# Kernel optimization log

Measured on AMD Instinct MI355X. Metric: run time of the kernel, lower is better.

Reference implementation:

```python
"""Hybrid bidirectional encoder block (Hymba-style parallel head groups).

Each layer: RMSNorm -> one combined input projection whose columns are split into
  (a) a Fourier channel group (FNet-style real part of a 2-D DFT over positions x
      channels, per channel group, followed by a per-group linear map), and
  (b) a LongNet-style dilated sliding-window attention group (q/k/v heads; every head
      evaluates the (window, dilation) pairs (128,1), (512,4), (2048,16) symmetrically
      around the query with strided key gathers and ALiBi distance penalties; branch
      outputs are merged weighted by their softmax denominators);
  the two group outputs are concatenated and sent through ONE output projection, then
  added to the residual. Then RMSNorm -> squared-ReLU MLP -> residual add.
A final RMSNorm is applied after the last layer.

Inputs:  x (BATCH, SEQ, D_MODEL) float32 plus per-layer parameters stacked over DEPTH.
Output:  (BATCH, SEQ, D_MODEL).
"""
import jax, jax.numpy as jnp
from jax import lax
import numpy as np

D_MODEL = 2048
BATCH = 4
SEQ = 4096
DEPTH = 1

MIX_WIDTH = D_MODEL
FOURIER_WIDTH = MIX_WIDTH // 2
N_FOURIER_GROUPS = 4
FOURIER_GROUP_DIM = FOURIER_WIDTH // N_FOURIER_GROUPS
ATTN_WIDTH = MIX_WIDTH - FOURIER_WIDTH
HEAD_DIM = 128
N_HEADS = ATTN_WIDTH // HEAD_DIM
WINDOW_DILATIONS = ((128, 1), (512, 4), (2048, 16))
D_FF = 4 * D_MODEL
IN_WIDTH = FOURIER_WIDTH + 3 * ATTN_WIDTH
RMS_EPS = 1e-6


def _rmsnorm(x, g):
    xf = x.astype(jnp.float32)
    inv = lax.rsqrt(jnp.mean(xf * xf, axis=-1, keepdims=True) + RMS_EPS)
    return (xf * inv * g.astype(jnp.float32)).astype(x.dtype)


def _alibi_slopes(n_heads):
    return jnp.asarray(2.0 ** (-8.0 * (np.arange(n_heads) + 1) / n_heads), dtype=jnp.float32)


def _dilated_branch(q, k, v, slopes, dilation, radius):
    """Symmetric dilated sliding window: query t attends t + j*dilation, |j| <= radius.
    Keys are gathered by stride via residue classes (positions r + dilation*m), then a
    banded block window of radius `radius` runs over m.
    q,k,v: (B,H,S,Dh). Returns o (B,H,S,Dh) normalised, row max (B,H,S), denom (B,H,S)."""
    B, H, S, Dh = q.shape
    M = S // dilation
    blk = radius
    nb = -(-M // blk)
    Mp = nb * blk

    def to_classes(t):
        return t.reshape(B, H, M, dilation, Dh).transpose(0, 1, 3, 2, 4)

    pad0 = ((0, 0), (0, 0), (0, 0))
    qc = jnp.pad(to_classes(q), pad0 + ((0, Mp - M), (0, 0))).reshape(B, H, dilation, nb, blk, Dh)
    kc = jnp.pad(to_classes(k), pad0 + ((blk, Mp - M + blk), (0, 0))).reshape(B, H, dilation, nb + 2, blk, Dh)
    vc = jnp.pad(to_classes(v), pad0 + ((blk, Mp - M + blk), (0, 0))).reshape(B, H, dilation, nb + 2, blk, Dh)
    kw = jnp.concatenate([kc[:, :, :, :-2], kc[:, :, :, 1:-1], kc[:, :, :, 2:]], axis=4)
    vw = jnp.concatenate([vc[:, :, :, :-2], vc[:, :, :, 1:-1], vc[:, :, :, 2:]], axis=4)

    mq = jnp.arange(nb)[:, None, None] * blk + jnp.arange(blk)[None, :, None]
    mk = jnp.arange(nb)[:, None, None] * blk - blk + jnp.arange(3 * blk)[None, None, :]
    rel = mk - mq
    valid = (jnp.abs(rel) <= radius) & (mk >= 0) & (mk < M)
    dist = (dilation * jnp.abs(rel)).astype(jnp.float32)

    s = jnp.einsum('bhrnqd,bhrnkd->bhrnqk', qc, kw).astype(jnp.float32)
    s = s - slopes[None, :, None, None, None, None] * dist
    s = jnp.where(valid, s, -jnp.inf)
    mx = jnp.max(s, axis=-1, keepdims=True)
    p = jnp.exp(s - mx)
    den = jnp.sum(p, axis=-1)
    o = jnp.einsum('bhrnqk,bhrnkd->bhrnqd', p.astype(v.dtype), vw).astype(jnp.float32) / den[..., None]

    def from_classes(t):
        tail = t.shape[5:]
        t = t.reshape((B, H, dilation, Mp) + tail)[:, :, :, :M]
        t = jnp.moveaxis(t, 2, 3)
        return t.reshape((B, H, S) + tail)

    return from_classes(o), from_classes(mx[..., 0]), from_classes(den)


def _dilated_attention(q, k, v):
    """Mixture of dilations, merged by softmax denominators. q,k,v: (B,H,S,Dh)."""
    slopes = _alibi_slopes(q.shape[1])
    outs, maxes, dens = [], [], []
    for window, dil in WINDOW_DILATIONS:
        o, m, d = _dilated_branch(q, k, v, slopes, dil, (window // 2) // dil)
        outs.append(o); maxes.append(m); dens.append(d)
    mx = jnp.stack(maxes)
    w = jnp.stack(dens) * jnp.exp(mx - jnp.max(mx, axis=0, keepdims=True))
    o = jnp.sum(w[..., None] * jnp.stack(outs), axis=0) / jnp.sum(w, axis=0)[..., None]
    return o


def _fourier_mix(u, w_f):
    """u: (B,S,FOURIER_WIDTH). Per channel group: Re(DFT2 over (positions, group channels)),
    orthonormal scaling, then per-group linear map."""
    B, S, _ = u.shape
    ug = u.reshape(B, S, N_FOURIER_GROUPS, FOURIER_GROUP_DIM).astype(jnp.float32)
    re = jnp.fft.fft2(ug, axes=(1, 3), norm="ortho").real.astype(u.dtype)
    y = jnp.einsum('bsgc,gce->bsge', re, w_f)
    return y.reshape(B, S, FOURIER_WIDTH)


def setup_inputs(seed: int = 0) -> dict:
    key = jax.random.key(seed)
    ks = jax.random.split(key, 10)
    f32 = jnp.float32
    x = jax.random.normal(ks[0], (BATCH, SEQ, D_MODEL), f32)
    norm_mix_g = 1.0 + 0.02 * jax.random.normal(ks[1], (DEPTH, D_MODEL), f32)
    w_in = jax.random.normal(ks[2], (DEPTH, D_MODEL, IN_WIDTH), f32) * D_MODEL ** -0.5
    w_fourier = jax.random.normal(ks[3], (DEPTH, N_FOURIER_GROUPS, FOURIER_GROUP_DIM, FOURIER_GROUP_DIM), f32) * FOURIER_GROUP_DIM ** -0.5
    w_out = jax.random.normal(ks[4], (DEPTH, MIX_WIDTH, D_MODEL), f32) * MIX_WIDTH ** -0.5
    norm_mlp_g = 1.0 + 0.02 * jax.random.normal(ks[5], (DEPTH, D_MODEL), f32)
    w_up = jax.random.normal(ks[6], (DEPTH, D_MODEL, D_FF), f32) * D_MODEL ** -0.5
    w_down = jax.random.normal(ks[7], (DEPTH, D_FF, D_MODEL), f32) * D_FF ** -0.5
    norm_final_g = 1.0 + 0.02 * jax.random.normal(ks[8], (D_MODEL,), f32)
    return {"x": x, "norm_mix_g": norm_mix_g, "w_in": w_in, "w_fourier": w_fourier,
            "w_out": w_out, "norm_mlp_g": norm_mlp_g, "w_up": w_up, "w_down": w_down,
            "norm_final_g": norm_final_g}


def reference(x, norm_mix_g, w_in, w_fourier, w_out, norm_mlp_g, w_up, w_down, norm_final_g):
    B, S, _ = x.shape
    h = x
    for layer in range(DEPTH):
        u = _rmsnorm(h, norm_mix_g[layer])
        proj = jnp.einsum('bsd,de->bse', u, w_in[layer])
        u_f = proj[..., :FOURIER_WIDTH]
        qkv = proj[..., FOURIER_WIDTH:].reshape(B, S, 3, N_HEADS, HEAD_DIM)
        q = jnp.transpose(qkv[:, :, 0], (0, 2, 1, 3)) * (HEAD_DIM ** -0.5)
        k = jnp.transpose(qkv[:, :, 1], (0, 2, 1, 3))
        v = jnp.transpose(qkv[:, :, 2], (0, 2, 1, 3))
        y_f = _fourier_mix(u_f, w_fourier[layer])
        y_a = _dilated_attention(q, k, v).astype(h.dtype)
        y_a = jnp.transpose(y_a, (0, 2, 1, 3)).reshape(B, S, ATTN_WIDTH)
        y = jnp.concatenate([y_f, y_a], axis=-1)
        h = h + jnp.einsum('bse,ed->bsd', y, w_out[layer])
        u = _rmsnorm(h, norm_mlp_g[layer])
        a = jnp.einsum('bsd,df->bsf', u, w_up[layer])
        a = jnp.square(jax.nn.relu(a))
        h = h + jnp.einsum('bsf,fd->bsd', a, w_down[layer])
    return _rmsnorm(h, norm_final_g)
```

## Files before the change

kernel.hip:

```cpp
#include <hip/hip_runtime.h>
#include <cstdio>
#include <cstdint>

constexpr int NB = 4, SEQ = 4096, DM = 2048, T = NB * SEQ, DFF = 8192;
constexpr int NH = 8;
constexpr float EPS = 1e-6f;
constexpr float LOG2E = 1.4426950408889634f;
constexpr float QSCALE = 0.08838834764831845f * LOG2E;

namespace pg8 {
#define PG8_LAS __attribute__((address_space(3)))
#define PG8_GAS __attribute__((address_space(1)))
__device__ __forceinline__ unsigned lane_id_fresh() { unsigned m = ~0u; asm volatile("" : "+s"(m)); return __builtin_amdgcn_mbcnt_hi(m, __builtin_amdgcn_mbcnt_lo(m, 0u)); }
typedef unsigned short bf16_t;
typedef short bf16x8 __attribute__((ext_vector_type(8)));
typedef float f32x4 __attribute__((ext_vector_type(4)));
typedef unsigned u32x4 __attribute__((ext_vector_type(4)));
typedef unsigned u32x2 __attribute__((ext_vector_type(2)));
constexpr int BM = 256, BK = 64, HALF = 128, HTB = HALF * BK * 2  , STAGE_BYTES = 8 * HTB, NXCD = 8, WGM = 4;

__host__ __device__ __forceinline__ int lds_byte(int r, int c) { const int st = (r >> 4) * 2 + (c >> 5), rr = r & 15, cc = c & 31, ob = rr * 64 + cc * 2; return st * 1024 + (ob ^ (((ob >> 9) & 1) << 5)); }
__host__ __device__ __forceinline__ void stage_rc(int b, int& R, int& C) { const int st = b / 1024, sb = b % 1024, swz = sb ^ (((sb >> 9) & 1) << 5); R = (st >> 1) * 16 + swz / 64; C = (st & 1) * 32 + (swz % 64) / 2; }
__host__ __device__ __forceinline__ int perm32(int rho) { const int n = rho >> 4, i = rho & 15; return 8 * (i >> 2) + 4 * n + (i & 3); }

// ... 112 lines not shown
                if (fq == 0) atomicAdd(ssq + r, s); }
    }
};
struct EpiResB {
    static constexpr bool PERM = true, AFTER_DRAIN = false;
    bf16_t* hb; float* ssq; int ldc;
    __device__ __forceinline__ void operator()(const f32x4 (&acc)[2][2][4][2], const Unit& u, int wr, int wc, int fr, int fq) const {
        { int l_ = (int)lane_id_fresh(); asm volatile("" : "+v"(l_)); fr = l_ & 15; fq = l_ >> 4; }
        const int row0 = u.pm * BM + wr * 64 + fr, col0 = u.pn * BM + wc * 32 + 8 * fq;
        u32x4 bv[2][4][2];
#pragma unroll
        for (int ai = 0; ai < 2; ++ai)
#pragma unroll
            for (int m = 0; m < 4; ++m) { const size_t off = (size_t)(row0 + ai * HALF + m * 16) * ldc + col0;
#pragma unroll
                for (int bj = 0; bj < 2; ++bj) bv[ai][m][bj] = *(const u32x4*)(hb + off + bj * HALF); }
#pragma unroll
        for (int ai = 0; ai < 2; ++ai)
#pragma unroll
            for (int m = 0; m < 4; ++m) { const int r = row0 + ai * HALF + m * 16; const size_t off = (size_t)r * ldc + col0; float s = 0.f;
#pragma unroll
                for (int bj = 0; bj < 2; ++bj) { const u32x4 b = bv[ai][m][bj];
                    f32x4 o0, o1;
                    o0[0] = __builtin_bit_cast(float, b.x << 16) + acc[ai][bj][m][0][0]; o0[1] = __builtin_bit_cast(float, b.x & 0xffff0000u) + acc[ai][bj][m][0][1];
                    o0[2] = __builtin_bit_cast(float, b.y << 16) + acc[ai][bj][m][0][2]; o0[3] = __builtin_bit_cast(float, b.y & 0xffff0000u) + acc[ai][bj][m][0][3];
                    o1[0] = __builtin_bit_cast(float, b.z << 16) + acc[ai][bj][m][1][0]; o1[1] = __builtin_bit_cast(float, b.z & 0xffff0000u) + acc[ai][bj][m][1][1];
                    o1[2] = __builtin_bit_cast(float, b.w << 16) + acc[ai][bj][m][1][2]; o1[3] = __builtin_bit_cast(float, b.w & 0xffff0000u) + acc[ai][bj][m][1][3];
                    s += ((o0[0] * o0[0] + o0[1] * o0[1]) + (o0[2] * o0[2] + o0[3] * o0[3])) + ((o1[0] * o1[0] + o1[1] * o1[1]) + (o1[2] * o1[2] + o1[3] * o1[3]));
                    u32x4 w; w.x = cvt_pk_bf16(o0[0], o0[1]); w.y = cvt_pk_bf16(o0[2], o0[3]); w.z = cvt_pk_bf16(o1[0], o1[1]); w.w = cvt_pk_bf16(o1[2], o1[3]);
                    *(u32x4*)(hb + off + bj * HALF) = w; }
                s += __shfl_xor(s, 16); s += __shfl_xor(s, 32);
                if (fq == 0) atomicAdd(ssq + r, s); }
    }
};
struct OneUnit {
    Unit u;
    __device__ __forceinline__ bool next(int i, Unit& o) const { if (i) return false; o = u; return true; }
    __device__ __forceinline__ void a_ready(const Unit&) const {}
    __device__ __forceinline__ void done(const Unit&) const {}
};
struct EpiDft1 {
    static constexpr bool PERM = true, AFTER_DRAIN = true;
    bf16_t* Tp; PG8_LAS unsigned char* lds;
    __device__ __forceinline__ void operator()(const f32x4 (&acc)[2][2][4][2], const Unit& u, int wr, int wc, int, int) const {
        int l_ = (int)lane_id_fresh(); asm volatile("" : "+v"(l_));
        const int fr = l_ & 15, fq = l_ >> 4;
        const int s1p = fr, kg = fq, part = kg >> 1, s1b = 8 * (kg & 1);
        bf16x8 bre, bim;
#pragma unroll
        for (int j = 0; j < 8; ++j) { const float ang = (float)(((s1b + j) * s1p) & 15) * (1.0f / 16.0f); const float c = __builtin_amdgcn_cosf(ang), sn = __builtin_amdgcn_sinf(ang);
            const float vre = part == 0 ? c : -sn, vim = part == 0 ? -sn : -c;
            bre[j] = (short)(cvt_pk_bf16(vre, 0.f) & 0xffffu); bim[j] = (short)(cvt_pk_bf16(vim, 0.f) & 0xffffu); }
        const int q = u.pn & 15, b = u.pn >> 4;
        float tc[4], ts[4];
#pragma unroll
        for (int i = 0; i < 4; ++i) { const float ang = (float)((q * 16 + 4 * kg + i) * s1p) * (1.0f / 4096.0f); tc[i] = __builtin_amdgcn_cosf(ang); ts[i] = __builtin_amdgcn_sinf(ang); }
        asm volatile("s_waitcnt vmcnt(0)" ::: "memory"); __builtin_amdgcn_s_barrier();
#pragma unroll
        for (int ai = 0; ai < 2; ++ai)
#pragma unroll
            for (int m = 0; m < 4; ++m) { const int R = ai * HALF + wr * 64 + m * 16 + fr;
#pragma unroll
                for (int bj = 0; bj < 2; ++bj) { const int c = 16 * bj + 4 * wc + fq, slot = ((c >> 1) + 16 * (c & 1)) ^ fr;
                    const f32x4 v0 = acc[ai][bj][m][0], v1 = acc[ai][bj][m][1];
                    u32x4 w; w.x = cvt_pk_bf16(v0[0], v0[1]); w.y = cvt_pk_bf16(v0[2], v0[3]); w.z = cvt_pk_bf16(v1[0], v1[1]); w.w = cvt_pk_bf16(v1[2], v1[3]);
                    *(PG8_LAS u32x4*)(lds + R * 512 + slot * 16) = w; } }
        asm volatile("s_waitcnt lgkmcnt(0)" ::: "memory"); __builtin_amdgcn_s_barrier();
        const int nl0 = (wr * 4 + wc) * 16;
        bf16_t* tout = Tp + (((size_t)b * 1024 + u.pm * 128 + nl0) * 16 + s1p) * 512 + q * 32 + 8 * kg;
        const int rdslot = s1p + 16 * (kg & 1);
#pragma unroll 4
        for (int j = 0; j < 16; ++j) { const int R = 2 * (nl0 + j) + part;
            const bf16x8 av = *(const PG8_LAS bf16x8*)(lds + R * 512 + ((rdslot ^ (R & 15)) * 16));
            const f32x4 z4 = {0.f, 0.f, 0.f, 0.f};
            const f32x4 cre = __builtin_amdgcn_mfma_f32_16x16x32_bf16(av, bre, z4, 0, 0, 0), cim = __builtin_amdgcn_mfma_f32_16x16x32_bf16(av, bim, z4, 0, 0, 0);
            u32x4 w;
            w.x = cvt_pk_bf16(cre[0] * tc[0] + cim[0] * ts[0], cim[0] * tc[0] - cre[0] * ts[0]); w.y = cvt_pk_bf16(cre[1] * tc[1] + cim[1] * ts[1], cim[1] * tc[1] - cre[1] * ts[1]);
            w.z = cvt_pk_bf16(cre[2] * tc[2] + cim[2] * ts[2], cim[2] * tc[2] - cre[2] * ts[2]); w.w = cvt_pk_bf16(cre[3] * tc[3] + cim[3] * ts[3], cim[3] * tc[3] - cre[3] * ts[3]);
            *(u32x4*)(tout + (size_t)j * 16 * 512) = w; }
    }
};
struct EpiResOut {
    static constexpr bool PERM = true, AFTER_DRAIN = false;
    const bf16_t* hb; float* ssq; float* out; const float* gf; unsigned* cnt; unsigned* tmo; int ldc; unsigned need;
    __device__ __forceinline__ void operator()(f32x4 (&acc)[2][2][4][2], const Unit& u, int wr, int wc, int fr, int fq) const {
        int l_ = (int)lane_id_fresh(); asm volatile("" : "+v"(l_)); fr = l_ & 15; fq = l_ >> 4;
        const int row0 = u.pm * BM + wr * 64 + fr, col0 = u.pn * BM + wc * 32 + 8 * fq;
        {
            u32x4 bv[2][4][2];
#pragma unroll
            for (int ai = 0; ai < 2; ++ai)
#pragma unroll
                for (int m = 0; m < 4; ++m) { const size_t off = (size_t)(row0 + ai * HALF + m * 16) * ldc + col0;
#pragma unroll
                    for (int bj = 0; bj < 2; ++bj) bv[ai][m][bj] = __builtin_nontemporal_load((const u32x4*)(hb + off + bj * HALF)); }
#pragma unroll
            for (int ai = 0; ai < 2; ++ai)
#pragma unroll
                for (int m = 0; m < 4; ++m) { const int r = row0 + ai * HALF + m * 16; float s = 0.f;
#pragma unroll
                    for (int bj = 0; bj < 2; ++bj) { const u32x4 b = bv[ai][m][bj];
                        f32x4 o0 = acc[ai][bj][m][0], o1 = acc[ai][bj][m][1];
                        o0[0] += __builtin_bit_cast(float, b.x << 16); o0[1] += __builtin_bit_cast(float, b.x & 0xffff0000u);
                        o0[2] += __builtin_bit_cast(float, b.y << 16); o0[3] += __builtin_bit_cast(float, b.y & 0xffff0000u);
                        o1[0] += __builtin_bit_cast(float, b.z << 16); o1[1] += __builtin_bit_cast(float, b.z & 0xffff0000u);
                        o1[2] += __builtin_bit_cast(float, b.w << 16); o1[3] += __builtin_bit_cast(float, b.w & 0xffff0000u);
                        s += ((o0[0] * o0[0] + o0[1] * o0[1]) + (o0[2] * o0[2] + o0[3] * o0[3])) + ((o1[0] * o1[0] + o1[1] * o1[1]) + (o1[2] * o1[2] + o1[3] * o1[3]));
                        acc[ai][bj][m][0] = o0; acc[ai][bj][m][1] = o1; }
                    s += __shfl_xor(s, 16); s += __shfl_xor(s, 32);
                    if (fq == 0) atomicAdd(ssq + r, s); }
        }
        asm volatile("s_waitcnt vmcnt(0)" ::: "memory");
        unsigned* c = cnt + (u.pm * 2 + wr) * 16;
        if (l_ == 0) (void)__hip_atomic_fetch_add(c, 1u, __ATOMIC_RELAXED, __HIP_MEMORY_SCOPE_AGENT);
        f32x4 gv[2][2];
#pragma unroll
        for (int bj = 0; bj < 2; ++bj)
#pragma unroll
            for (int n = 0; n < 2; ++n) gv[bj][n] = *(const f32x4*)(gf + col0 + bj * HALF + 4 * n);
        { unsigned sp = 0u;
          while (__hip_atomic_load(c, __ATOMIC_RELAXED, __HIP_MEMORY_SCOPE_AGENT) < need) { __builtin_amdgcn_s_sleep(1);
              if ((++sp & 255u) == 0u) { if (__hip_atomic_load(tmo, __ATOMIC_RELAXED, __HIP_MEMORY_SCOPE_AGENT)) break; if (sp > (1u << 20)) { atomicAdd(tmo, 1u); break; } } } }
        float iv[2][4];
#pragma unroll
        for (int ai = 0; ai < 2; ++ai)
#pragma unroll
            for (int m = 0; m < 4; ++m) iv[ai][m] = __hip_atomic_load(ssq + row0 + ai * HALF + m * 16, __ATOMIC_RELAXED, __HIP_MEMORY_SCOPE_AGENT);
#pragma unroll
        for (int ai = 0; ai < 2; ++ai)
#pragma unroll
            for (int m = 0; m < 4; ++m) { const float inv = __builtin_amdgcn_rsqf(iv[ai][m] * (1.0f / DM) + EPS); float* rowp = out + (size_t)(row0 + ai * HALF + m * 16) * ldc + col0;
#pragma unroll
                for (int bj = 0; bj < 2; ++bj) { *(f32x4*)(rowp + bj * HALF) = acc[ai][bj][m][0] * inv * gv[bj][0]; *(f32x4*)(rowp + bj * HALF + 4) = acc[ai][bj][m][1] * inv * gv[bj][1]; } }
    }
};
struct EpiY {
    static constexpr bool PERM = true, AFTER_DRAIN = false;
    bf16_t* O; int ldc;
    __device__ __forceinline__ void operator()(const f32x4 (&acc)[2][2][4][2], const Unit& u, int wr, int wc, int fr, int fq) const {
        { int l_ = (int)lane_id_fresh(); asm volatile("" : "+v"(l_)); fr = l_ & 15; fq = l_ >> 4; }
        const int rl0 = wr * 64 + fr, col0 = u.pn * BM + wc * 32 + 8 * fq; const int tok0 = (u.pm >> 4) * 4096 + (u.pm & 15);
#pragma unroll
        for (int ai = 0; ai < 2; ++ai)
#pragma unroll
            for (int m = 0; m < 4; ++m) { const int rl = rl0 + ai * HALF + m * 16; bf16_t* rowp = O + (size_t)(tok0 + 16 * rl) * ldc + col0;
#pragma unroll
                for (int bj = 0; bj < 2; ++bj) { const f32x4 v0 = acc[ai][bj][m][0], v1 = acc[ai][bj][m][1];
                    u32x4 w; w.x = cvt_pk_bf16(v0[0], v0[1]); w.y = cvt_pk_bf16(v0[2], v0[3]); w.z = cvt_pk_bf16(v1[0], v1[1]); w.w = cvt_pk_bf16(v1[2], v1[3]);
                    *(u32x4*)(rowp + bj * HALF) = w; } }
    }
};

typedef int v4i_t __attribute__((ext_vector_type(4)));
template <class Epi, class Sched, class Addr, bool ALIGN_EPI, int TSW = 0>
__device__ __forceinline__ void gemm_phase(PG8_LAS unsigned char* lds, const int K, const Addr g, const Sched& S, const Epi& E, const int wid  ) {
    int lane_ = (int)lane_id_fresh(); asm volatile("" : "+v"(lane_));
    const int lane = lane_, tid = wid * 64 + lane, wr = wid >> 2, wc = wid & 3, fr = lane & 15, fq = lane >> 4;
    const int nt = K / BK;
    unsigned voffA[2], voffB[2];
#pragma unroll
    for (int i = 0; i < 2; ++i) { int R, C; stage_rc(tid * 16 + i * 8192, R, C); const int Rb = Epi::PERM ? ((R & ~31) + perm32(R & 31)) : R;
        voffA[i] = g.voffA(R, C); voffB[i] = g.voffB(Rb, C); }
    const size_t kstep = (size_t)(BK * 2);
    const size_t hstepA = g.hA(), hstepB = g.hB();
    const unsigned ldsw = (unsigned)wid * 1024u;
    const int aoff = lds_byte(wr * 64 + fr, fq * 8), boff = lds_byte(wc * 32 + fr, fq * 8);
#define PG8_SA(b, h) (((b) * 2 + (h)) * HTB)
#define PG8_SB(b, h) ((4 + (b) * 2 + (h)) * HTB)
#define PG8_STAGE(bufoff, gbase, voff) do { _Pragma("unroll") for (int _i = 0; _i < 2; ++_i) { unsigned _vo = (voff)[_i]; asm volatile("" : "+v"(_vo)); \
        __builtin_amdgcn_global_load_lds((const PG8_GAS unsigned*)((const PG8_GAS char*)(gbase) + _vo), (PG8_LAS unsigned*)(lds + (bufoff) + ldsw + _i * 8192), 16, 0, 0); } } while (0)
#define PG8_LDA(dst, b, h) do { _Pragma("unroll") for (int m = 0; m < 4; ++m) _Pragma("unroll") for (int k = 0; k < 2; ++k) dst[m][k] = *(const PG8_LAS bf16x8*)(lds + PG8_SA(b, h) + aoff + m * 2048 + k * 1024); } while (0)
#define PG8_LDB(dst, b, h) do { _Pragma("unroll") for (int n = 0; n < 2; ++n) _Pragma("unroll") for (int k = 0; k < 2; ++k) dst[n][k] = *(const PG8_LAS bf16x8*)(lds + PG8_SB(b, h) + boff + n * 2048 + k * 1024); } while (0)
#define PG8_MMA(ai, bj, At, Bt) do { __builtin_amdgcn_s_setprio(1); _Pragma("unroll") for (int m = 0; m < 4; ++m) _Pragma("unroll") for (int n = 0; n < 2; ++n) _Pragma("unroll") for (int k = 0; k < 2; ++k) \
        acc[ai][bj][m][n] = __builtin_amdgcn_mfma_f32_16x16x32_bf16(Bt[n][k], At[m][k], acc[ai][bj][m][n], 0, 0, 0); __builtin_amdgcn_s_setprio(0); } while (0)
#define PG8_CAT(x, y) __builtin_shufflevector(__builtin_bit_cast(v4i_t, x), __builtin_bit_cast(v4i_t, y), 0, 1, 2, 3, 4, 5, 6, 7)
#define PG8_MMA8(ai, bj, At, Bt) do { __builtin_amdgcn_s_setprio(1); _Pragma("unroll") for (int m = 0; m < 4; ++m) _Pragma("unroll") for (int n = 0; n < 2; ++n) \
        acc[ai][bj][m][n] = __builtin_amdgcn_mfma_scale_f32_16x16x128_f8f6f4(PG8_CAT(Bt[n][0], Bt[n][1]), PG8_CAT(At[m][0], At[m][1]), acc[ai][bj][m][n], 0, 0, 0, 0, 0, 0); __builtin_amdgcn_s_setprio(0); } while (0)
#define PG8_WAIT_V(n) asm volatile("s_waitcnt vmcnt(" #n ")" ::: "memory")
#define PG8_WAIT_L(n) asm volatile("s_waitcnt lgkmcnt(" #n ")" ::: "memory")
#define PG8_BAR __builtin_amdgcn_s_barrier()
#define PG8_SCHED __builtin_amdgcn_sched_barrier(0)
    Unit cur, nxt; int ui = 0;
    if (!S.next(0, cur)) return;
    f32x4 acc[2][2][4][2];
#pragma unroll
    for (int a = 0; a < 2; ++a)
#pragma unroll
        for (int b = 0; b < 2; ++b)
#pragma unroll
            for (int m = 0; m < 4; ++m)
#pragma unroll
                for (int n = 0; n < 2; ++n) acc[a][b][m][n] = (f32x4){0.f, 0.f, 0.f, 0.f};
    bf16x8 At[4][2], B0[2][2], B1[2][2];
    const char* cA = g.a(cur); const char* cB = g.b(cur);
    S.a_ready(cur);
    PG8_STAGE(PG8_SB(0, 0), cB, voffB); PG8_STAGE(PG8_SB(0, 1), cB + hstepB, voffB); PG8_STAGE(PG8_SA(0, 0), cA, voffA); PG8_STAGE(PG8_SA(0, 1), cA + hstepA, voffA);
    if (wr == 1) PG8_BAR;
    PG8_WAIT_V(2); PG8_BAR;
    PG8_STAGE(PG8_SB(1, 0), cB + kstep, voffB); PG8_STAGE(PG8_SA(1, 0), cA + kstep, voffA); PG8_STAGE(PG8_SB(1, 1), cB + hstepB + kstep, voffB);
    PG8_WAIT_V(6); PG8_BAR;
    for (;;) {
        const bool has_next = S.next(ui + 1, nxt);
        const char* nA = has_next ? g.a(nxt) : cA;
        const char* nB = has_next ? g.b(nxt) : cB;
#define PG8_BODY(MM) \
            const bool last = (t == nt - 2); \
            const char* a1 = cA + (size_t)(t + 1) * kstep; \
            const char* a2 = last ? nA : cA + (size_t)(t + 2) * kstep; const char* b2 = last ? nB : cB + (size_t)(t + 2) * kstep; \
            const char* a3 = a2 + kstep; const char* b3 = b2 + kstep; \
            if (last && has_next) S.a_ready(nxt); \
            PG8_LDB(B0, 0, 0); PG8_LDB(B1, 0, 1); PG8_SCHED; PG8_LDA(At, 0, 0); PG8_STAGE(PG8_SA(1, 1), a1 + hstepA, voffA); \
            PG8_WAIT_V(8); PG8_WAIT_L(0); PG8_BAR; MM(0, 0, At, B0); MM(0, 1, At, B1); PG8_BAR; PG8_SCHED; \
            PG8_LDA(At, 0, 1); PG8_STAGE(PG8_SB(0, 0), b2, voffB); PG8_STAGE(PG8_SB(0, 1), b2 + hstepB, voffB); PG8_STAGE(PG8_SA(0, 0), a2, voffA); \
            PG8_WAIT_V(8); PG8_WAIT_L(0); PG8_BAR; MM(1, 0, At, B0); MM(1, 1, At, B1); PG8_BAR; PG8_SCHED; \
            PG8_LDB(B0, 1, 0); PG8_LDB(B1, 1, 1); PG8_SCHED; PG8_LDA(At, 1, 0); PG8_STAGE(PG8_SA(0, 1), a2 + hstepA, voffA); \
            PG8_WAIT_V(8); PG8_WAIT_L(0); PG8_BAR; MM(0, 0, At, B0); MM(0, 1, At, B1); PG8_BAR; PG8_SCHED; \
            PG8_LDA(At, 1, 1); PG8_STAGE(PG8_SB(1, 0), b3, voffB); PG8_STAGE(PG8_SB(1, 1), b3 + hstepB, voffB); PG8_STAGE(PG8_SA(1, 0), a3, voffA); \
            PG8_WAIT_V(8); PG8_WAIT_L(0); PG8_BAR; MM(1, 0, At, B0); MM(1, 1, At, B1); PG8_BAR; PG8_SCHED;
        { const int tmid = (TSW > 0 && TSW < nt) ? TSW : nt;
          _Pragma("unroll 1") for (int t = 0; t < tmid; t += 2) { PG8_BODY(PG8_MMA) }
          if constexpr (TSW > 0) { _Pragma("unroll 1") for (int t = tmid; t < nt; t += 2) { PG8_BODY(PG8_MMA8) } } }
#undef PG8_BODY
        if constexpr (ALIGN_EPI) { if (wr == 0) PG8_BAR; }
        E(acc, cur, wr, wc, 0, 0); S.done(cur);
        if (!has_next) break;
#pragma unroll
        for (int a = 0; a < 2; ++a)
#pragma unroll
            for (int b = 0; b < 2; ++b)
#pragma unroll
                for (int m = 0; m < 4; ++m)
#pragma unroll
                    for (int n = 0; n < 2; ++n) acc[a][b][m][n] = (f32x4){0.f, 0.f, 0.f, 0.f};
        cur = nxt; cA = nA; cB = nB; ++ui;
        if constexpr (ALIGN_EPI) { if (wr == 1) PG8_BAR; }
    }
    if constexpr (!Epi::AFTER_DRAIN) PG8_WAIT_V(0);
    if constexpr (!ALIGN_EPI) { if (wr == 0) PG8_BAR; }
    PG8_BAR;
#undef PG8_SA
#undef PG8_SB
#undef PG8_STAGE
#undef PG8_LDA
#undef PG8_LDB
#undef PG8_MMA
#undef PG8_MMA8
#undef PG8_CAT
#undef PG8_WAIT_V
#undef PG8_WAIT_L
#undef PG8_BAR
#undef PG8_SCHED
}
}

typedef unsigned short bf16_t;
typedef short bf16x8 __attribute__((ext_vector_type(8)));
typedef float f32x4 __attribute__((ext_vector_type(4)));
typedef unsigned v4u __attribute__((ext_vector_type(4)));
#define GAS __attribute__((address_space(1)))
#define LAS __attribute__((address_space(3)))
using pg8::lane_id_fresh;
constexpr int NWAVES = 8;
constexpr int WGM_F = 16, WGM_Q = 8, WGM_O = 1, WGM_U = 4, WGM_D = 4;

constexpr size_t MiB = 1u << 20;
constexpr size_t WS_CTL = 0, CTL_ZERO_BYTES = 1 * MiB;
constexpr int CW_BAR = 4096;
constexpr int CW_EXCH = 16384;
constexpr size_t WS_SSQ1 = 256 * 1024;
constexpr size_t WS_SSQ2 = 384 * 1024;
constexpr size_t WS_INV0 = 1 * MiB;
constexpr size_t WS_TRIG2 = 3 * MiB;
constexpr size_t WS_ABT  = 2 * MiB;
constexpr size_t WS_WINT = 4 * MiB;
constexpr size_t WS_WO   = 28 * MiB;
constexpr size_t WS_WUP  = 36 * MiB;
constexpr size_t WS_WD   = 68 * MiB;
constexpr size_t WS_H1B  = 100 * MiB;
constexpr size_t WS_XB   = 164 * MiB;
constexpr size_t WS_Y    = 324 * MiB;
constexpr size_t WS_Q    = 228 * MiB;
constexpr size_t WS_ZT   = 388 * MiB;
constexpr size_t WS_A    = 324 * MiB;
constexpr size_t WS_END  = 452 * MiB;
static_assert(WS_SSQ2 + (size_t)T * 4 <= CTL_ZERO_BYTES, "ssq inside the memset region");

constexpr int RING_BYTES = 131072;
constexpr int LDSCTL_OFF = RING_BYTES, MISC_OFF = LDSCTL_OFF + 320;
constexpr int LDS_BYTES = 147456;

#define LDS_WAIT() asm volatile("s_waitcnt lgkmcnt(0)" ::: "memory")
__device__ __forceinline__ unsigned f2bf(float f) { unsigned u = __builtin_bit_cast(unsigned, f); return (u + 0x7fffu + ((u >> 16) & 1u)) >> 16; }
__device__ __forceinline__ unsigned pk2(float lo, float hi) { return f2bf(lo) | (f2bf(hi) << 16); }
__device__ __forceinline__ float bf2f(unsigned v) { return __builtin_bit_cast(float, v << 16); }
__device__ __forceinline__ float wave_sum(float v) {
#pragma unroll
    for (int o = 1; o < 64; o <<= 1) v += __shfl_xor(v, o);
    return v;
}
__device__ __forceinline__ float wave_max(float v) {
#pragma unroll
    for (int o = 1; o < 64; o <<= 1) v = fmaxf(v, __shfl_xor(v, o));
    return v;
}

#define XB_TMO      128
#define XB_XCNT(j)  (256  + 64 * (j))
#define XB_XSUB(j)  (1280 + 64 * (j))
#define XB_XGEN(j)  (2304 + 64 * (j))
#define XB_TOP      3328
#define XB_TOPGEN   3392
#define XCD_BAR_WORDS 3456
#define XB_SPIN_CAP (1u << 20)
__device__ __forceinline__ unsigned xb_ld(unsigned* p)              { return __hip_atomic_load(p, __ATOMIC_RELAXED, __HIP_MEMORY_SCOPE_AGENT); }
__device__ __forceinline__ unsigned xb_add(unsigned* p, unsigned v) { return __hip_atomic_fetch_add(p, v, __ATOMIC_RELAXED, __HIP_MEMORY_SCOPE_AGENT); }
__device__ __forceinline__ unsigned xb_xcc_id() { return (unsigned)__builtin_amdgcn_s_getreg((3 << 11) | 20) & 0xFu; }
#define XB_SPIN(cond, bar) do { unsigned _sp = 0; while (cond) { __builtin_amdgcn_s_sleep(1); \
    if ((++_sp & 255u) == 0u) { if (xb_ld(&(bar)[XB_TMO])) break; if (_sp > XB_SPIN_CAP) { atomicAdd(&(bar)[XB_TMO], 1u); break; } } } } while (0)
struct XcdBarrier { unsigned* bar; unsigned x; volatile LAS unsigned* st; };
__device__ __forceinline__ XcdBarrier xcd_barrier_post(unsigned* bar, volatile LAS unsigned* st) {
    XcdBarrier b; b.bar = bar; b.x = xb_xcc_id(); b.st = st;
    if (threadIdx.x == 0) (void)xb_add(&bar[XB_XCNT(b.x)], 1u);
    return b;
}
__device__ __forceinline__ void xcd_barrier_complete(unsigned* bar, unsigned x, unsigned& nloc, unsigned& nx) {
    const unsigned G = gridDim.x * gridDim.y * gridDim.z;
    unsigned sum, cnt, mine, sp = 0u;
    for (;;) {
        sum = 0u; cnt = 0u; mine = 0u;
#pragma unroll
        for (unsigned j = 0; j < 16; ++j) { const unsigned c = xb_ld(&bar[XB_XCNT(j)]); sum += c; cnt += (c > 0u) ? 1u : 0u; mine = (j == x) ? c : mine; }
        if (sum == G) break;
        __builtin_amdgcn_s_sleep(1);
        if ((++sp & 255u) == 0u) { if (xb_ld(&bar[XB_TMO])) break; if (sp > XB_SPIN_CAP) { atomicAdd(&bar[XB_TMO], 1u); break; } }
    }
    nloc = mine > 0u ? mine : 1u; nx = cnt > 0u ? cnt : 1u;
}
__device__ __forceinline__ void xcd_barrier(const XcdBarrier& b, const int wave) {
    asm volatile("s_waitcnt vmcnt(0)" ::: "memory");
    __syncthreads();
    if (wave == 0 && lane_id_fresh() == 0u) {
        unsigned* bar = b.bar;
        __builtin_amdgcn_s_waitcnt(0);
        unsigned nloc = b.st[0], nx = b.st[1];
        if (nloc == 0u) { xcd_barrier_complete(bar, b.x, nloc, nx); b.st[0] = nloc; b.st[1] = nx; }
        const unsigned old = xb_add(&bar[XB_XSUB(b.x)], 1u);
        const unsigned gen = old / nloc;
        if (old + 1u == (gen + 1u) * nloc) {
            __builtin_amdgcn_fence(__ATOMIC_RELEASE, "agent");
            asm volatile("s_waitcnt vmcnt(0)" ::: "memory");
            const unsigned og = xb_add(&bar[XB_TOP], 1u);
            const unsigned tg = og / nx;
            if (og + 1u == (tg + 1u) * nx) xb_add(&bar[XB_TOPGEN], 1u);
            else XB_SPIN(xb_ld(&bar[XB_TOPGEN]) == tg, bar);
            __builtin_amdgcn_fence(__ATOMIC_ACQUIRE, "agent");
            xb_add(&bar[XB_XGEN(b.x)], 1u);
            asm volatile("s_waitcnt vmcnt(0)" ::: "memory");
        } else {
            XB_SPIN(xb_ld(&bar[XB_XGEN(b.x)]) == gen, bar);
            __builtin_amdgcn_fence(__ATOMIC_ACQUIRE, "agent");
            asm volatile("s_waitcnt vmcnt(0)" ::: "memory");
        }
    }
    __syncthreads();
}

__device__ __forceinline__ void p0_transpose_item(const float* W, int ldw, int col_off, int K, int N, const float* rs, bf16_t* WT, LAS float* scr, int item, int lane) {
    const int nblk = N / 32, kb = item / nblk, nb = item % nblk, k0 = 64 * kb, n0 = 32 * nb;
    const int r8 = lane >> 3, c4 = (lane & 7) * 4;
    f32x4 v[8]; float sc[8];
#pragma unroll
    for (int i = 0; i < 8; ++i) { const int kk = 8 * i + r8; v[i] = __builtin_nontemporal_load((const GAS f32x4*)(W + (size_t)(k0 + kk) * ldw + col_off + n0 + c4)); sc[i] = rs ? rs[k0 + kk] : 1.0f; }
#pragma unroll
    for (int i = 0; i < 8; ++i) { LAS float* d = scr + (8 * i + r8) * 33 + c4; d[0] = v[i].x * sc[i]; d[1] = v[i].y * sc[i]; d[2] = v[i].z * sc[i]; d[3] = v[i].w * sc[i]; }
    LDS_WAIT();
    const int c = lane & 7;
// ... 334 lines not shown
    const int vwave = (G % 8 == 0) ? (int)(((blockIdx.x & 7) * (G >> 3) + (blockIdx.x >> 3)) * NWAVES + wave) : gw;
    {
        LAS unsigned char* wl = lds + wave * 16384;
        int lna = (int)lane_id_fresh(); asm volatile("" : "+v"(lna));
        constexpr int NU = NB * NH * 256;
#define AT_DEC_AB(U_, QP, KP, VP, TQ, DL, SL, PP, MP) do { const int pr_ = (U_) >> 8, sl_ = (U_) & 255, h_ = pr_ & 7; const size_t hb_ = (size_t)(pr_ >> 3) * SEQ * 1024 + h_ * 128; \
            const size_t hm_ = (size_t)pr_ * SEQ * 128; QP = qkv + hm_; KP = qkv + (size_t)T * 1024 + hm_ / 2; VP = qkv + (size_t)2 * T * 1024 + hm_ / 2; const float s2_ = exp2f(-(float)(h_ + 1)) * LOG2E; \
            if (sl_ < 128) { DL = 16; TQ = 512 * (sl_ >> 4) + (sl_ & 15); PP = part0 + hm_; MP = mlb0 + (size_t)pr_ * SEQ * 2; } \
            else { const int s_ = sl_ - 128; DL = 4; TQ = 128 * (s_ >> 2) + (s_ & 3); PP = part1 + hm_; MP = mlb1 + (size_t)pr_ * SEQ * 2; } SL = s2_ * (float)DL; } while (0)
        int U = vwave;
        if (U < NU) {
            const bf16_t *cq, *ck, *cv, *nq, *nk, *nv; bf16_t *cp, *np_; float *cm, *nm; int ctq, cdl, ntq = 0, ndl = 1; float csl, nsl = 0.f;
            AT_DEC_AB(U, cq, ck, cv, ctq, cdl, csl, cp, cm);
            nq = cq; nk = ck; nv = cv; np_ = cp; nm = cm;
            bf16x8 qr[8];
            at_unit_prologue(wl, qr, cq, ck, cv, ctq, cdl, lna);
#pragma unroll 1
            for (;;) {
                const int Un = U + NGW; const bool hn = Un < NU;
                if (hn) AT_DEC_AB(Un, nq, nk, nv, ntq, ndl, nsl, np_, nm);
                attn_unit(false, hn, wl, cq, ck, cv, ctq, cdl, csl, qr, nq, nk, nv, ntq, ndl, cp, cm, nullptr, nullptr, nullptr, nullptr, nullptr, lna);
                if (!hn) break;
                U = Un; cq = nq; ck = nk; cv = nv; ctq = ntq; cdl = ndl; csl = nsl; cp = np_; cm = nm;
            }
        }
#undef AT_DEC_AB
    }
    xcd_barrier(bar, wave);

    {
        LAS unsigned char* wl = lds + wave * 16384;
        int lna = (int)lane_id_fresh(); asm volatile("" : "+v"(lna));
        constexpr int NU = NB * NH * 128;
#define AT_DEC_C(U_, QP, KP, VP, TQ, SL, P0, P1, M0, M1, YP) do { const int pr_ = (U_) >> 7, h_ = pr_ & 7, b_ = pr_ >> 3; const size_t hb_ = (size_t)b_ * SEQ * 1024 + h_ * 128; \
            const size_t hm_ = (size_t)pr_ * SEQ * 128; QP = qkv + hm_; KP = qkv + (size_t)T * 1024 + hm_ / 2; VP = qkv + (size_t)2 * T * 1024 + hm_ / 2; SL = exp2f(-(float)(h_ + 1)) * LOG2E; TQ = 32 * ((U_) & 127); \
            P0 = part0 + hm_; P1 = part1 + hm_; M0 = mlb0 + (size_t)pr_ * SEQ * 2; M1 = mlb1 + (size_t)pr_ * SEQ * 2; YP = (bf16_t*)((unsigned char*)y + (size_t)b_ * SEQ * 3072 + 2048 + h_ * 128); } while (0)
        int U = vwave;
        if (U < NU) {
            const bf16_t *cq, *ck, *cv, *nq, *nk, *nv, *c0, *c1, *n0, *n1; const float *cm0, *cm1, *nm0, *nm1; bf16_t *cy, *ny; int ctq, ntq = 0; float csl, nsl = 0.f;
            AT_DEC_C(U, cq, ck, cv, ctq, csl, c0, c1, cm0, cm1, cy);
            nq = cq; nk = ck; nv = cv; n0 = c0; n1 = c1; nm0 = cm0; nm1 = cm1; ny = cy;
            bf16x8 qr[8];
            at_unit_prologue(wl, qr, cq, ck, cv, ctq, 1, lna);
#pragma unroll 1
            for (;;) {
                const int Un = U + NGW; const bool hn = Un < NU;
                if (hn) AT_DEC_C(Un, nq, nk, nv, ntq, nsl, n0, n1, nm0, nm1, ny);
                attn_unit(true, hn, wl, cq, ck, cv, ctq, 1, csl, qr, nq, nk, nv, ntq, 1, nullptr, nullptr, c0, c1, cm0, cm1, cy, lna);
                if (!hn) break;
                U = Un; cq = nq; ck = nk; cv = nv; ctq = ntq; csl = nsl; c0 = n0; c1 = n1; cm0 = nm0; cm1 = nm1; cy = ny;
            }
        }
#undef AT_DEC_C
        asm volatile("s_waitcnt vmcnt(0)" ::: "memory");
        __syncthreads();
    }

    {
        pg8::AddrF2 g{trig2, zt}; pg8::StaticOrder S; S.init(64 * 256, 1024, G, (int)blockIdx.x);
        pg8::EpiY E{y, 1536};
        pg8::gemm_phase<pg8::EpiY, pg8::StaticOrder, pg8::AddrF2, true>(lds, 512, g, S, E, wave);
    }
    xcd_barrier(bar, wave);

    {
        pg8::AddrStd g{y, wo, 1536, 1536, 30, 0u}; pg8::StaticOrder S; S.init(T, 2048, G, (int)blockIdx.x, WGM_O);
        pg8::EpiResXb E{xb, h1b, ssq1, 2048, 1.0f / 32.0f};
        pg8::gemm_phase<pg8::EpiResXb, pg8::StaticOrder, pg8::AddrStd, true, 16>(lds, 1536, g, S, E, wave);
    }
    xcd_barrier(bar, wave);

    const bool fuse7 = G >= (T / 2 / 256) * (DM / 256);
    for (int half = 0; half < 2; ++half) {
        const size_t roff = (size_t)half * (T / 2);
        bf16_t* const ab = (fuse7 && half) ? (bf16_t*)(ws + WS_XB) : abuf;
        {
            pg8::AddrStd g{h1b + roff * DM, wup, 2048, 2048, 30, 0u}; pg8::StaticOrder S; S.init(T / 2, DFF, G, (int)blockIdx.x, WGM_U);
            pg8::EpiB<2, 2, false> E{ab, DFF, ssq1 + roff, nullptr, 0, 0, 1.f};
            pg8::gemm_phase<pg8::EpiB<2, 2, false>, pg8::StaticOrder, pg8::AddrStd, true>(lds, 2048, g, S, E, wave);
        }
        xcd_barrier(bar, wave);
        if (fuse7) {
            pg8::AddrStd g{ab, wd, DFF, DFF, 30, 0u}; pg8::StaticOrder S; S.init(T / 2, 2048, G, (int)blockIdx.x, WGM_D);
            pg8::EpiResOut E{h1b + roff * DM, ssq2 + roff, out + roff * DM, g_fin, (unsigned*)(ws + WS_CTL) + CW_EXCH + half * 1024, (unsigned*)(ws + WS_CTL) + CW_BAR + XB_TMO, 2048, 32u};
            pg8::gemm_phase<pg8::EpiResOut, pg8::StaticOrder, pg8::AddrStd, true>(lds, DFF, g, S, E, wave);
        } else {
            pg8::AddrStd g{abuf, wd, DFF, DFF, 30, 0u}; pg8::StaticOrder S; S.init(T / 2, 2048, G, (int)blockIdx.x, WGM_D);
            pg8::EpiResB E{h1b + roff * DM, ssq2 + roff, 2048};
            pg8::gemm_phase<pg8::EpiResB, pg8::StaticOrder, pg8::AddrStd, true>(lds, DFF, g, S, E, wave);
            xcd_barrier(bar, wave);
        }
    }
    if (fuse7) return;

    const int lane7 = (int)lane_id_fresh();
    for (int m = gw; m < T; m += NGW) {
        const GAS v4u* hr = (const GAS v4u*)(h1b + (size_t)m * DM) + lane7; GAS f32x4* xr = (GAS f32x4*)(out + (size_t)m * DM) + 2 * lane7; const GAS f32x4* gr = (const GAS f32x4*)g_fin + 2 * lane7;
        const float inv = 1.0f / sqrtf(ssq2[m] * (1.0f / DM) + EPS);
#pragma unroll
        for (int j = 0; j < 4; ++j) { const v4u b = __builtin_nontemporal_load(&hr[64 * j]); const f32x4 g0 = gr[128 * j], g1 = gr[128 * j + 1];
            __builtin_nontemporal_store((f32x4){bf2f(b.x & 0xffffu) * inv * g0.x, bf2f(b.x >> 16) * inv * g0.y, bf2f(b.y & 0xffffu) * inv * g0.z, bf2f(b.y >> 16) * inv * g0.w}, &xr[128 * j]);
            __builtin_nontemporal_store((f32x4){bf2f(b.z & 0xffffu) * inv * g1.x, bf2f(b.z >> 16) * inv * g1.y, bf2f(b.w & 0xffffu) * inv * g1.z, bf2f(b.w >> 16) * inv * g1.w}, &xr[128 * j + 1]); }
    }
}

extern "C" void kernel_launch(void* const* d_in, const int* in_sizes, int n_in, void* d_out, int out_size, void* d_ws, size_t ws_size, hipStream_t stream) {
    static int grid = 0;
    if (grid == 0) {
        if (n_in != 9 || in_sizes[0] != T * DM || out_size != T * DM || ws_size < WS_END) {
            fprintf(stderr, "kernel_launch: unexpected shapes: n_in %d in0 %d out %d ws %zu (need >= %zu)\n", n_in, n_in > 0 ? in_sizes[0] : -1, out_size, ws_size, (size_t)WS_END);
            grid = -1; return; }
        int dev = 0, cus = 0, per_cu = 0;
        if (hipGetDevice(&dev) != hipSuccess || hipDeviceGetAttribute(&cus, hipDeviceAttributeMultiprocessorCount, dev) != hipSuccess) { fprintf(stderr, "kernel_launch: device query failed\n"); grid = -1; return; }
        if (hipFuncSetAttribute((const void*)mk_fwd, hipFuncAttributeMaxDynamicSharedMemorySize, LDS_BYTES) != hipSuccess) { fprintf(stderr, "kernel_launch: hipFuncSetAttribute failed\n"); grid = -1; return; }
        if (hipOccupancyMaxActiveBlocksPerMultiprocessor(&per_cu, (const void*)mk_fwd, NWAVES * 64, LDS_BYTES) != hipSuccess || per_cu < 1) {
            fprintf(stderr, "kernel_launch: occupancy query reports %d workgroups per CU; need 1\n", per_cu); (void)hipGetLastError(); grid = -1; return; }
        grid = cus;
    }
    if (grid < 0) return;
    if (hipMemsetAsync((char*)d_ws + WS_CTL, 0, CTL_ZERO_BYTES, stream) != hipSuccess) { fprintf(stderr, "kernel_launch: hipMemsetAsync failed\n"); return; }
    Args a{};
    for (int i = 0; i < 9; ++i) a.in[i] = (const float*)d_in[i];
    a.out = (float*)d_out; a.ws = (unsigned char*)d_ws;
    hipLaunchKernelGGL(mk_fwd, dim3(grid), dim3(NWAVES * 64), LDS_BYTES, stream, a);
    const hipError_t le = hipPeekAtLastError();
    if (le != hipSuccess) fprintf(stderr, "kernel_launch: launch failed: %s\n", hipGetErrorName(le));
}
```

Measured before the change: 1.317 ms.

## Pack row sum-of-squares and arrival count into one 64-bit fixed-point atomic

In the fused down-projection epilogue, each row's sum of squares is now accumulated as a fixed-point value in a 64-bit atomic whose upper bits also count contributions. This replaces the float atomicAdd, the vmcnt(0) drain and the separate per-block counter increment. Waiters poll the packed word and read the sum from the same load, so the extra counter atomic and the ordering stall go away. The cost is fixed-point quantization of the sum of squares (scale 16384) and reliance on the new workspace region starting at zero. Smaller tweaks pin the GEMM staging addresses in scalar registers via asm constraints and route pk2 through the hardware bf16 pack instruction.

```diff
diff --git a/kernel.hip b/kernel.hip
--- a/kernel.hip
+++ b/kernel.hip
@@ -218,7 +218,7 @@
 };
 struct EpiResOut {
     static constexpr bool PERM = true, AFTER_DRAIN = false;
-    const bf16_t* hb; float* ssq; float* out; const float* gf; unsigned* cnt; unsigned* tmo; int ldc; unsigned need;
+    const bf16_t* hb; unsigned long long* sx; float* out; const float* gf; unsigned* tmo; int ldc; unsigned need;
     __device__ __forceinline__ void operator()(f32x4 (&acc)[2][2][4][2], const Unit& u, int wr, int wc, int fr, int fq) const {
         int l_ = (int)lane_id_fresh(); asm volatile("" : "+v"(l_)); fr = l_ & 15; fq = l_ >> 4;
         const int row0 = u.pm * BM + wr * 64 + fr, col0 = u.pn * BM + wc * 32 + 8 * fq;
@@ -244,24 +244,27 @@
                         s += ((o0[0] * o0[0] + o0[1] * o0[1]) + (o0[2] * o0[2] + o0[3] * o0[3])) + ((o1[0] * o1[0] + o1[1] * o1[1]) + (o1[2] * o1[2] + o1[3] * o1[3]));
                         acc[ai][bj][m][0] = o0; acc[ai][bj][m][1] = o1; }
                     s += __shfl_xor(s, 16); s += __shfl_xor(s, 32);
-                    if (fq == 0) atomicAdd(ssq + r, s); }
-        }
-        asm volatile("s_waitcnt vmcnt(0)" ::: "memory");
-        unsigned* c = cnt + (u.pm * 2 + wr) * 16;
-        if (l_ == 0) (void)__hip_atomic_fetch_add(c, 1u, __ATOMIC_RELAXED, __HIP_MEMORY_SCOPE_AGENT);
+                    if (fq == 0) (void)__hip_atomic_fetch_add(sx + r, (1ull << 40) | (unsigned long long)(s * 16384.0f + 0.5f), __ATOMIC_RELAXED, __HIP_MEMORY_SCOPE_AGENT); }
+        }
         f32x4 gv[2][2];
 #pragma unroll
         for (int bj = 0; bj < 2; ++bj)
 #pragma unroll
             for (int n = 0; n < 2; ++n) gv[bj][n] = *(const f32x4*)(gf + col0 + bj * HALF + 4 * n);
+        float iv[2][4];
         { unsigned sp = 0u;
-          while (__hip_atomic_load(c, __ATOMIC_RELAXED, __HIP_MEMORY_SCOPE_AGENT) < need) { __builtin_amdgcn_s_sleep(1);
+          { const unsigned long long* w0 = sx + (u.pm * BM + wr * 64);
+            while ((unsigned)(__hip_atomic_load(w0, __ATOMIC_RELAXED, __HIP_MEMORY_SCOPE_AGENT) >> 40) < need) { __builtin_amdgcn_s_sleep(2);
+                if ((++sp & 255u) == 0u) { if (__hip_atomic_load(tmo, __ATOMIC_RELAXED, __HIP_MEMORY_SCOPE_AGENT)) break; if (sp > (1u << 20)) { atomicAdd(tmo, 1u); break; } } } }
+          for (;;) { bool ok = true;
+#pragma unroll
+              for (int ai = 0; ai < 2; ++ai)
+#pragma unroll
+                  for (int m = 0; m < 4; ++m) { const unsigned long long w = __hip_atomic_load(sx + row0 + ai * HALF + m * 16, __ATOMIC_RELAXED, __HIP_MEMORY_SCOPE_AGENT);
+                      ok = ok && ((unsigned)(w >> 40) >= need); iv[ai][m] = (float)(unsigned)w * (1.0f / 16384.0f); }
+              if (__all(ok)) break;
+              __builtin_amdgcn_s_sleep(1);
               if ((++sp & 255u) == 0u) { if (__hip_atomic_load(tmo, __ATOMIC_RELAXED, __HIP_MEMORY_SCOPE_AGENT)) break; if (sp > (1u << 20)) { atomicAdd(tmo, 1u); break; } } } }
-        float iv[2][4];
-#pragma unroll
-        for (int ai = 0; ai < 2; ++ai)
-#pragma unroll
-            for (int m = 0; m < 4; ++m) iv[ai][m] = __hip_atomic_load(ssq + row0 + ai * HALF + m * 16, __ATOMIC_RELAXED, __HIP_MEMORY_SCOPE_AGENT);
 #pragma unroll
         for (int ai = 0; ai < 2; ++ai)
 #pragma unroll
@@ -303,7 +306,7 @@
     const int aoff = lds_byte(wr * 64 + fr, fq * 8), boff = lds_byte(wc * 32 + fr, fq * 8);
 #define PG8_SA(b, h) (((b) * 2 + (h)) * HTB)
 #define PG8_SB(b, h) ((4 + (b) * 2 + (h)) * HTB)
-#define PG8_STAGE(bufoff, gbase, voff) do { _Pragma("unroll") for (int _i = 0; _i < 2; ++_i) { unsigned _vo = (voff)[_i]; asm volatile("" : "+v"(_vo)); \
+#define PG8_STAGE(bufoff, gbase, voff) do { _Pragma("unroll") for (int _i = 0; _i < 2; ++_i) { const unsigned _vo = (voff)[_i]; \
         __builtin_amdgcn_global_load_lds((const PG8_GAS unsigned*)((const PG8_GAS char*)(gbase) + _vo), (PG8_LAS unsigned*)(lds + (bufoff) + ldsw + _i * 8192), 16, 0, 0); } } while (0)
 #define PG8_LDA(dst, b, h) do { _Pragma("unroll") for (int m = 0; m < 4; ++m) _Pragma("unroll") for (int k = 0; k < 2; ++k) dst[m][k] = *(const PG8_LAS bf16x8*)(lds + PG8_SA(b, h) + aoff + m * 2048 + k * 1024); } while (0)
 #define PG8_LDB(dst, b, h) do { _Pragma("unroll") for (int n = 0; n < 2; ++n) _Pragma("unroll") for (int k = 0; k < 2; ++k) dst[n][k] = *(const PG8_LAS bf16x8*)(lds + PG8_SB(b, h) + boff + n * 2048 + k * 1024); } while (0)
@@ -340,18 +343,21 @@
         const char* nA = has_next ? g.a(nxt) : cA;
         const char* nB = has_next ? g.b(nxt) : cB;
 #define PG8_BODY(MM) \
+            asm volatile("" : "+v"(voffA[0]), "+v"(voffA[1]), "+v"(voffB[0]), "+v"(voffB[1]));   \
             const bool last = (t == nt - 2); \
             const char* a1 = cA + (size_t)(t + 1) * kstep; \
             const char* a2 = last ? nA : cA + (size_t)(t + 2) * kstep; const char* b2 = last ? nB : cB + (size_t)(t + 2) * kstep; \
             const char* a3 = a2 + kstep; const char* b3 = b2 + kstep; \
+            const char* a1h = a1 + hstepA; const char* a2h = a2 + hstepA; const char* b2h = b2 + hstepB; const char* b3h = b3 + hstepB; \
+            asm volatile("" : "+s"(a1h), "+s"(a2), "+s"(a2h), "+s"(a3), "+s"(b2), "+s"(b2h), "+s"(b3), "+s"(b3h));   \
             if (last && has_next) S.a_ready(nxt); \
-            PG8_LDB(B0, 0, 0); PG8_LDB(B1, 0, 1); PG8_SCHED; PG8_LDA(At, 0, 0); PG8_STAGE(PG8_SA(1, 1), a1 + hstepA, voffA); \
+            PG8_LDB(B0, 0, 0); PG8_LDB(B1, 0, 1); PG8_SCHED; PG8_LDA(At, 0, 0); PG8_STAGE(PG8_SA(1, 1), a1h, voffA); \
             PG8_WAIT_V(8); PG8_WAIT_L(0); PG8_BAR; MM(0, 0, At, B0); MM(0, 1, At, B1); PG8_BAR; PG8_SCHED; \
-            PG8_LDA(At, 0, 1); PG8_STAGE(PG8_SB(0, 0), b2, voffB); PG8_STAGE(PG8_SB(0, 1), b2 + hstepB, voffB); PG8_STAGE(PG8_SA(0, 0), a2, voffA); \
+            PG8_LDA(At, 0, 1); PG8_STAGE(PG8_SB(0, 0), b2, voffB); PG8_STAGE(PG8_SB(0, 1), b2h, voffB); PG8_STAGE(PG8_SA(0, 0), a2, voffA); \
             PG8_WAIT_V(8); PG8_WAIT_L(0); PG8_BAR; MM(1, 0, At, B0); MM(1, 1, At, B1); PG8_BAR; PG8_SCHED; \
-            PG8_LDB(B0, 1, 0); PG8_LDB(B1, 1, 1); PG8_SCHED; PG8_LDA(At, 1, 0); PG8_STAGE(PG8_SA(0, 1), a2 + hstepA, voffA); \
+            PG8_LDB(B0, 1, 0); PG8_LDB(B1, 1, 1); PG8_SCHED; PG8_LDA(At, 1, 0); PG8_STAGE(PG8_SA(0, 1), a2h, voffA); \
             PG8_WAIT_V(8); PG8_WAIT_L(0); PG8_BAR; MM(0, 0, At, B0); MM(0, 1, At, B1); PG8_BAR; PG8_SCHED; \
-            PG8_LDA(At, 1, 1); PG8_STAGE(PG8_SB(1, 0), b3, voffB); PG8_STAGE(PG8_SB(1, 1), b3 + hstepB, voffB); PG8_STAGE(PG8_SA(1, 0), a3, voffA); \
+            PG8_LDA(At, 1, 1); PG8_STAGE(PG8_SB(1, 0), b3, voffB); PG8_STAGE(PG8_SB(1, 1), b3h, voffB); PG8_STAGE(PG8_SA(1, 0), a3, voffA); \
             PG8_WAIT_V(8); PG8_WAIT_L(0); PG8_BAR; MM(1, 0, At, B0); MM(1, 1, At, B1); PG8_BAR; PG8_SCHED;
         { const int tmid = (TSW > 0 && TSW < nt) ? TSW : nt;
           _Pragma("unroll 1") for (int t = 0; t < tmid; t += 2) { PG8_BODY(PG8_MMA) }
@@ -404,6 +410,7 @@
 constexpr int CW_BAR = 4096;
 constexpr int CW_EXCH = 16384;
 constexpr size_t WS_SSQ1 = 256 * 1024;
+constexpr size_t WS_SSQX = 512 * 1024;
 constexpr size_t WS_SSQ2 = 384 * 1024;
 constexpr size_t WS_INV0 = 1 * MiB;
 constexpr size_t WS_TRIG2 = 3 * MiB;
@@ -427,7 +434,7 @@
 
 #define LDS_WAIT() asm volatile("s_waitcnt lgkmcnt(0)" ::: "memory")
 __device__ __forceinline__ unsigned f2bf(float f) { unsigned u = __builtin_bit_cast(unsigned, f); return (u + 0x7fffu + ((u >> 16) & 1u)) >> 16; }
-__device__ __forceinline__ unsigned pk2(float lo, float hi) { return f2bf(lo) | (f2bf(hi) << 16); }
+__device__ __forceinline__ unsigned pk2(float lo, float hi) { return pg8::cvt_pk_bf16(lo, hi); }
 __device__ __forceinline__ float bf2f(unsigned v) { return __builtin_bit_cast(float, v << 16); }
 __device__ __forceinline__ float wave_sum(float v) {
 #pragma unroll
@@ -928,7 +935,7 @@
         xcd_barrier(bar, wave);
         if (fuse7) {
             pg8::AddrStd g{ab, wd, DFF, DFF, 30, 0u}; pg8::StaticOrder S; S.init(T / 2, 2048, G, (int)blockIdx.x, WGM_D);
-            pg8::EpiResOut E{h1b + roff * DM, ssq2 + roff, out + roff * DM, g_fin, (unsigned*)(ws + WS_CTL) + CW_EXCH + half * 1024, (unsigned*)(ws + WS_CTL) + CW_BAR + XB_TMO, 2048, 32u};
+            pg8::EpiResOut E{h1b + roff * DM, (unsigned long long*)(ws + WS_SSQX) + roff, out + roff * DM, g_fin, (unsigned*)(ws + WS_CTL) + CW_BAR + XB_TMO, 2048, 32u};
             pg8::gemm_phase<pg8::EpiResOut, pg8::StaticOrder, pg8::AddrStd, true>(lds, DFF, g, S, E, wave);
         } else {
             pg8::AddrStd g{abuf, wd, DFF, DFF, 30, 0u}; pg8::StaticOrder S; S.init(T / 2, 2048, G, (int)blockIdx.x, WGM_D);
```

After: 1.317 ms. About the same (-0.0%).
